# Kernel tuning notes

Hardware: AMD Instinct MI355X
Metric: run time of the kernel (lower is better)

The kernel has to match this reference:

```python
import jax, jax.numpy as jnp
from jax import lax

D_MODEL = 1024
BATCH = 8
SEQ = 2048
DEPTH = 2

GRID_W = 64
CTX_LEN = 256
RET_HEADS = 4
RET_DIM = 64
RET_W = RET_HEADS * RET_DIM
RET_CHUNK = 128
MLA_HEADS = 8
MLA_NOPE = 64
MLA_ROPE = 32
MLA_V = 64
MLA_Q_RANK = 256
MLA_KV_RANK = 128
MLA_W = MLA_HEADS * MLA_V
POOL_GROUPS = 4
POOL_WINDOWS = (2, 4, 8, 16)
POOL_W = D_MODEL - RET_W - MLA_W
POOL_GDIM = POOL_W // POOL_GROUPS
MIX_W = RET_W + MLA_W + POOL_W
IN_SIZES = (RET_W, RET_W, RET_W, RET_W, MLA_Q_RANK, MLA_KV_RANK, MLA_ROPE, POOL_W)
IN_W = sum(IN_SIZES)
D_FF = 4 * D_MODEL
Q_BLOCK = 128
ROPE_BASE = 10000.0
EPS = 1e-6


def rmsnorm(x, g):
    xf = x.astype(jnp.float32)
    y = xf * lax.rsqrt(jnp.mean(xf * xf, axis=-1, keepdims=True) + EPS)
    return (y * g.astype(jnp.float32)).astype(x.dtype)


def modulate(h, shift, scale):
    return h * (1.0 + scale) + shift


def head_norm(o):
    of = o.astype(jnp.float32)
    mu = jnp.mean(of, axis=-1, keepdims=True)
    var = jnp.mean(jnp.square(of - mu), axis=-1, keepdims=True)
    return (of - mu) * lax.rsqrt(var + EPS)


def flip(a):
    return jnp.flip(a, axis=1)


def split_proj(p):
    idx, acc = [], 0
    for s in IN_SIZES[:-1]:
        acc += s
        idx.append(acc)
    return jnp.split(p, idx, axis=-1)


def axial_rope_tables(length, dim):
    rows = length // GRID_W
    row = jnp.repeat(jnp.arange(rows), GRID_W).astype(jnp.float32)
    col = jnp.tile(jnp.arange(GRID_W), rows).astype(jnp.float32)
    n_freq = dim // 4
    inv = ROPE_BASE ** (-jnp.arange(n_freq, dtype=jnp.float32) / n_freq)
    ang = jnp.concatenate([row[:, None] * inv, col[:, None] * inv], axis=-1)
    return jnp.cos(ang), jnp.sin(ang)


def apply_rope(x, cos, sin):
    shape = (x.shape[1],) + (1,) * (x.ndim - 3) + (cos.shape[-1],)
    cos = cos.reshape(shape).astype(x.dtype)
    sin = sin.reshape(shape).astype(x.dtype)
    x1, x2 = jnp.split(x, 2, axis=-1)
    return jnp.concatenate([x1 * cos - x2 * sin, x1 * sin + x2 * cos], axis=-1)


def ret_states(k, v, log_g, s0):
    B, L, H, dk = k.shape
    n = L // RET_CHUNK
    kc = k.reshape(B, n, RET_CHUNK, H, dk)
    vc = v.reshape(B, n, RET_CHUNK, H, -1)
    pos = jnp.arange(RET_CHUNK, dtype=jnp.float32)
    w_k = jnp.exp(log_g[:, None] * (RET_CHUNK - 1.0 - pos)[None, :])
    u = jnp.einsum('bnjhd,hj,bnjhe->nbhde', kc, w_k, vc)
    g_chunk = jnp.exp(log_g * RET_CHUNK)[None, :, None, None]

    def step(s, u_c):
        return g_chunk * s + u_c, s

    s_fin, s_start = lax.scan(step, s0, u)
    return jnp.moveaxis(s_start, 0, 1), s_fin


def ret_outputs(q, k, v, log_g, s_start, inclusive):
    B, L, H, dk = q.shape
    n = L // RET_CHUNK
    qc = q.reshape(B, n, RET_CHUNK, H, dk)
    kc = k.reshape(B, n, RET_CHUNK, H, dk)
    vc = v.reshape(B, n, RET_CHUNK, H, -1)
    pos = jnp.arange(RET_CHUNK, dtype=jnp.float32)
    diff = pos[:, None] - pos[None, :]
    mask = (diff >= 0) if inclusive else (diff > 0)
    d_in = jnp.where(mask[None], jnp.exp(log_g[:, None, None] * jnp.where(mask, diff, 0.0)[None]), 0.0)
    s = jnp.einsum('bnihd,bnjhd->bnhij', qc, kc) * d_in
    o = jnp.einsum('bnhij,bnjhe->bnihe', s, vc)
    w_q = jnp.exp(log_g[:, None] * (pos + 1.0)[None, :])
    o = o + jnp.einsum('bnihd,hi,bnhde->bnihe', qc, w_q, s_start)
    return o.reshape(B, L, H, -1)


def retention_bidir(q, k, v, lg, s0_f, s0_b):
    st_f, fin_f = ret_states(k, v, lg[0], s0_f)
    qb, kb, vb = flip(q), flip(k), flip(v)
    st_b, fin_b = ret_states(kb, vb, lg[1], s0_b)
    o = ret_outputs(q, k, v, lg[0], st_f, True) + flip(ret_outputs(qb, kb, vb, lg[1], st_b, False))
    return o, fin_f, fin_b


def retention_out(o, g):
    B, L = o.shape[:2]
    return jax.nn.silu(g) * head_norm(o).reshape(B, L, RET_W).astype(g.dtype)


def mla_q(cq, q_norm, w_uq):
    B, L, _ = cq.shape
    q = (rmsnorm(cq, q_norm) @ w_uq).reshape(B, L, MLA_HEADS, MLA_NOPE + MLA_ROPE)
    return q[..., :MLA_NOPE], q[..., MLA_NOPE:]


def mla_kv(ckv, kv_norm, w_ukv):
    B, L, _ = ckv.shape
    kv = (rmsnorm(ckv, kv_norm) @ w_ukv).reshape(B, L, MLA_HEADS, MLA_NOPE + MLA_V)
    return kv[..., :MLA_NOPE], kv[..., MLA_NOPE:]


def mla_attend(q_nope, q_pe, k_nope, k_pe, v):
    scale = (MLA_NOPE + MLA_ROPE) ** -0.5
    s = (jnp.einsum('bqhd,bkhd->bhqk', q_nope, k_nope)
         + jnp.einsum('bqhr,bkr->bhqk', q_pe, k_pe)) * scale
    p = jax.nn.softmax(s.astype(jnp.float32), axis=-1).astype(v.dtype)
    return jnp.einsum('bhqk,bkhe->bqhe', p, v)


def blocked_attend(q_nope, q_pe, k_nope, k_pe, v):
    B, L, H, _ = q_nope.shape
    nb = L // Q_BLOCK
    qn = jnp.moveaxis(q_nope.reshape(B, nb, Q_BLOCK, H, -1), 1, 0)
    qp = jnp.moveaxis(q_pe.reshape(B, nb, Q_BLOCK, H, -1), 1, 0)
    o = lax.map(lambda a: mla_attend(a[0], a[1], k_nope, k_pe, v), (qn, qp))
    return jnp.moveaxis(o, 0, 1).reshape(B, L, H, -1)


def pool_branch(u, w_pool, pool_scale):
    B, L, C = u.shape
    win = jnp.repeat(jnp.asarray(POOL_WINDOWS, jnp.int32), POOL_GDIM)
    t = jnp.arange(L, dtype=jnp.int32)[:, None]
    lo = jnp.clip(t - win // 2, 0, L)
    hi = jnp.clip(t - win // 2 + win, 0, L)
    cs = jnp.pad(jnp.cumsum(u.astype(jnp.float32), axis=1), ((0, 0), (1, 0), (0, 0)))
    tot = (jnp.take_along_axis(cs, jnp.broadcast_to(hi[None], (B, L, C)), axis=1)
           - jnp.take_along_axis(cs, jnp.broadcast_to(lo[None], (B, L, C)), axis=1))
    pooled = (tot / (hi - lo).astype(jnp.float32) - u.astype(jnp.float32)).astype(u.dtype)
    y = jnp.einsum('blgc,gcd->blgd', pooled.reshape(B, L, POOL_GROUPS, POOL_GDIM), w_pool)
    return y.reshape(B, L, C) * pool_scale


def token_mix(hx, hc, w_in, q_norm, w_uq, kv_norm, w_ukv, decay_logit, w_pool, pool_scale, w_out, need_ctx):
    B, L, _ = hx.shape
    rq_l, rk_l, rv_l, rg_l, cq_l, ckv_l, kpe_l, u_l = split_proj(hx @ w_in)
    rq_c, rk_c, rv_c, rg_c, cq_c, ckv_c, kpe_c, u_c = split_proj(hc @ w_in)

    def ret_heads(a):
        return a.reshape(a.shape[0], a.shape[1], RET_HEADS, RET_DIM)
    k_scale = RET_DIM ** -0.5
    cos_r, sin_r = axial_rope_tables(L, RET_DIM)
    ql = apply_rope(ret_heads(rq_l), cos_r, sin_r)
    kl = apply_rope(ret_heads(rk_l), cos_r, sin_r) * k_scale
    vl = ret_heads(rv_l)
    qc, kc, vc = ret_heads(rq_c), ret_heads(rk_c) * k_scale, ret_heads(rv_c)
    lg = jax.nn.log_sigmoid(decay_logit.astype(jnp.float32))
    s_zero = jnp.zeros((B, RET_HEADS, RET_DIM, RET_DIM), jnp.float32)
    if need_ctx:
        o_rc, fin_f, fin_b = retention_bidir(qc, kc, vc, lg, s_zero, s_zero)
    else:
        _, fin_f = ret_states(kc, vc, lg[0], s_zero)
        _, fin_b = ret_states(flip(kc), flip(vc), lg[1], s_zero)
    o_rl, _, _ = retention_bidir(ql, kl, vl, lg, fin_f, fin_b)
    ret_l = retention_out(o_rl, rg_l)

    cos_m, sin_m = axial_rope_tables(L, MLA_ROPE)
    qn_l, qp_l = mla_q(cq_l, q_norm, w_uq)
    qp_l = apply_rope(qp_l, cos_m, sin_m)
    kn_l, v_l = mla_kv(ckv_l, kv_norm, w_ukv)
    kpe_l = apply_rope(kpe_l, cos_m, sin_m)
    kn_c, v_c = mla_kv(ckv_c, kv_norm, w_ukv)
    kn_all = jnp.concatenate([kn_c, kn_l], axis=1)
    kpe_all = jnp.concatenate([kpe_c, kpe_l], axis=1)
    v_all = jnp.concatenate([v_c, v_l], axis=1)
    mla_l = blocked_attend(qn_l, qp_l, kn_all, kpe_all, v_all).reshape(B, L, MLA_W)

    pool_l = pool_branch(u_l, w_pool, pool_scale)

    out_l = jnp.concatenate([ret_l, mla_l, pool_l], axis=-1) @ w_out
    if not need_ctx:
        return out_l, None
    Lc = hc.shape[1]
    qn_c, qp_c = mla_q(cq_c, q_norm, w_uq)
    mla_c = mla_attend(qn_c, qp_c, kn_c, kpe_c, v_c).reshape(B, Lc, MLA_W)
    out_c = jnp.concatenate([retention_out(o_rc, rg_c), mla_c, pool_branch(u_c, w_pool, pool_scale)], axis=-1) @ w_out
    return out_l, out_c


def sq_relu_mlp(h, w1, w2):
    return jnp.square(jax.nn.relu(h @ w1)) @ w2


def setup_inputs(seed: int = 0) -> dict:
    key = jax.random.key(seed)
    ks = jax.random.split(key, 20)
    f32 = jnp.float32

    def nrm(k, shape, fan_in):
        return jax.random.normal(k, shape, f32) * (fan_in ** -0.5)

    def gain(k, shape):
        return 1.0 + 0.02 * jax.random.normal(k, shape, f32)

    base = 1.0 - 2.0 ** (-5.0 - jnp.arange(RET_HEADS, dtype=f32))
    logit = jnp.log(base) - jnp.log1p(-base)
    ret_decay_logit = jnp.broadcast_to(logit, (DEPTH, 2, RET_HEADS)) + 0.1 * jax.random.normal(ks[12], (DEPTH, 2, RET_HEADS), f32)
    return {
        "x": jax.random.normal(ks[0], (BATCH, SEQ, D_MODEL), f32),
        "c": jax.random.normal(ks[1], (BATCH, D_MODEL), f32),
        "ctx": jax.random.normal(ks[2], (BATCH, CTX_LEN, D_MODEL), f32),
        "c_ctx": jax.random.normal(ks[3], (D_MODEL,), f32),
        "w_ada": nrm(ks[4], (DEPTH, D_MODEL, 6 * D_MODEL), D_MODEL),
        "b_ada": 0.01 * jax.random.normal(ks[5], (DEPTH, 6 * D_MODEL), f32),
        "norm_mix": gain(ks[6], (DEPTH, D_MODEL)),
        "w_in": nrm(ks[7], (DEPTH, D_MODEL, IN_W), D_MODEL),
        "q_norm": gain(ks[8], (DEPTH, MLA_Q_RANK)),
        "w_uq": nrm(ks[9], (DEPTH, MLA_Q_RANK, MLA_HEADS * (MLA_NOPE + MLA_ROPE)), MLA_Q_RANK),
        "kv_norm": gain(ks[10], (DEPTH, MLA_KV_RANK)),
        "w_ukv": nrm(ks[11], (DEPTH, MLA_KV_RANK, MLA_HEADS * (MLA_NOPE + MLA_V)), MLA_KV_RANK),
        "ret_decay_logit": ret_decay_logit,
        "w_pool": nrm(ks[13], (DEPTH, POOL_GROUPS, POOL_GDIM, POOL_GDIM), POOL_GDIM),
        "pool_scale": 1.0 + 0.1 * jax.random.normal(ks[14], (DEPTH, POOL_W), f32),
        "w_out": nrm(ks[15], (DEPTH, MIX_W, D_MODEL), MIX_W),
        "norm_mlp": gain(ks[16], (DEPTH, D_MODEL)),
        "w_ff1": nrm(ks[17], (DEPTH, D_MODEL, D_FF), D_MODEL),
        "w_ff2": nrm(ks[18], (DEPTH, D_FF, D_MODEL), D_FF),
        "norm_final": gain(ks[19], (D_MODEL,)),
    }


def reference(x, c, ctx, c_ctx, w_ada, b_ada, norm_mix, w_in, q_norm, w_uq, kv_norm, w_ukv,
              ret_decay_logit, w_pool, pool_scale, w_out, norm_mlp, w_ff1, w_ff2, norm_final):
    h = ctx
    for l in range(DEPTH):
        last = l == DEPTH - 1
        mod_x = (jax.nn.silu(c) @ w_ada[l] + b_ada[l])[:, None, :]
        mod_c = jax.nn.silu(c_ctx) @ w_ada[l] + b_ada[l]
        sh1, sc1, g1, sh2, sc2, g2 = jnp.split(mod_x, 6, axis=-1)
        csh1, csc1, cg1, csh2, csc2, cg2 = jnp.split(mod_c, 6, axis=-1)

        hx = modulate(rmsnorm(x, norm_mix[l]), sh1, sc1)
# ... rest of the reference not shown
```

## Files before the change

kernel.hip:

```cpp
#include <hip/hip_runtime.h>
#include <hip/hip_cooperative_groups.h>
#include <cstdio>
#include <cstdint>
namespace cg = cooperative_groups;

#define LAS __attribute__((address_space(3)))
typedef unsigned short bf16_t;
typedef short bf16x8 __attribute__((ext_vector_type(8)));
typedef float f32x4 __attribute__((ext_vector_type(4)));
typedef float f32x16 __attribute__((ext_vector_type(16)));
typedef unsigned u32x4 __attribute__((ext_vector_type(4)));
typedef unsigned u32x2 __attribute__((ext_vector_type(2)));

constexpr int D = 1024, NB = 8, SEQ = 2048, CTX = 256;
constexpr int ML = NB * SEQ;
constexpr int MC = NB * CTX;
constexpr int MT = ML + MC;
constexpr int FF = 4096, INW = 1696, NIN = 1536;
constexpr float EPS = 1e-6f;
constexpr float QSCALE = 0.10206207261596575f * 1.4426950408889634f;

constexpr size_t MiB = 1u << 20;
constexpr size_t WS_WIN = 0;
constexpr size_t WS_WUQ = 7 * MiB;
// ... 526 lines not shown
    int row = row_lo + fresh_bx() * 8 + wave; const int step = G * 8;
    f32x4 v[4], vn[4], vnn[4], c1[4], c1n[4], c1nn[4], c0[4], c0n[4], c0nn[4], g4[4];
#pragma unroll
    for (int j = 0; j < 4; ++j) g4[j] = *(const __attribute__((address_space(1))) f32x4*)(gain + (64 * j + lane) * 4);
#define NORM_LD(dst_, sc_, sh_, r_) do { if ((r_) < nrows) { const float* src_ = (r_) < ML ? src_lat + (size_t)(r_) * D : src_ctx + (size_t)((r_) - ML) * D; \
        const float* mr_ = mod + (size_t)((r_) < ML ? ((r_) >> 11) : 8) * 6144; \
        _Pragma("unroll") for (int j_ = 0; j_ < 4; ++j_) { dst_[j_] = *(const __attribute__((address_space(1))) f32x4*)(src_ + (64 * j_ + lane) * 4); \
            sc_[j_] = *(const __attribute__((address_space(1))) f32x4*)(mr_ + sc_off + (64 * j_ + lane) * 4); sh_[j_] = *(const __attribute__((address_space(1))) f32x4*)(mr_ + sh_off + (64 * j_ + lane) * 4); } } } while (0)
    NORM_LD(v, c1, c0, row); NORM_LD(vn, c1n, c0n, row + step);
    while (row < nrows) {
        NORM_LD(vnn, c1nn, c0nn, row + 2 * step);
        const bool lat = row < ML;
        float ss = 0.f;
#pragma unroll
        for (int j = 0; j < 4; ++j) {
            if (part && !lat) {
#pragma unroll
                for (int ks = 0; ks < 4; ++ks) v[j] += *(const f32x4*)(part + ((size_t)ks * MC + (row - ML)) * D + (64 * j + lane) * 4);
                *(f32x4*)(src_ctx + (size_t)(row - ML) * D + (64 * j + lane) * 4) = v[j];
            }
            ss += (v[j][0] * v[j][0] + v[j][1] * v[j][1]) + (v[j][2] * v[j][2] + v[j][3] * v[j][3]);
        }
        const float rstd = rsqrtf(wave_sum(ss) * (1.f / D) + EPS);
#pragma unroll
        for (int j = 0; j < 4; ++j) {
            const int c = (64 * j + lane) * 4;
            const f32x4 y = v[j] * rstd * g4[j] * (c1[j] + 1.f) + c0[j];
            u32x2 w; w.x = cvt_pk_bf16(y[0], y[1]); w.y = cvt_pk_bf16(y[2], y[3]);
            *(u32x2*)(dst + (size_t)row * D + c) = w;
        }
#pragma unroll
        for (int j = 0; j < 4; ++j) { v[j] = vn[j]; vn[j] = vnn[j]; c1[j] = c1n[j]; c1n[j] = c1nn[j]; c0[j] = c0n[j]; c0n[j] = c0nn[j]; }
        row += step;
    }
#undef NORM_LD
}

__device__ __forceinline__ bf16x8 pack8(const float* p) {
    u32x4 w; w.x = cvt_pk_bf16(p[0], p[1]); w.y = cvt_pk_bf16(p[2], p[3]); w.z = cvt_pk_bf16(p[4], p[5]); w.w = cvt_pk_bf16(p[6], p[7]);
    return __builtin_bit_cast(bf16x8, w);
}
__device__ __forceinline__ bf16x8 ldv8(const LAS unsigned char* p0, const LAS unsigned char* p1) {
    const u32x2 lo = *(const LAS u32x2*)p0, hi = *(const LAS u32x2*)p1;
    u32x4 w; w.x = lo.x; w.y = lo.y; w.z = hi.x; w.w = hi.y; return __builtin_bit_cast(bf16x8, w);
}

constexpr int KSTR_R = 144, KBUF_R = 64 * KSTR_R;
__device__ __forceinline__ void ret_unit(LAS unsigned char* lds, const bf16_t* RQ, const bf16_t* RK, const bf16_t* RVT, const bf16_t* RG, bf16_t* MIX,
                                         int b, int h, int qb, bool ctxq, float lf, float lb, int tid, int wave, int lane) {
    const int q = lane & 31, hi = lane >> 5;
    const int nct = ctxq ? 0 : 4, ntile = ctxq ? 4 : 36;
    const int ctxbase = ML + b * CTX, selfbase = ctxq ? ctxbase : b * SEQ;
    const int tq = qb * 256 + wave * 32 + q, qrow = selfbase + tq;
    bf16x8 qf[4];
#pragma unroll
    for (int ks = 0; ks < 4; ++ks) qf[ks] = *(const bf16x8*)(RQ + (size_t)qrow * 256 + h * 64 + ks * 16 + hi * 8);
    f32x16 o0, o1;
#pragma unroll
    for (int r = 0; r < 16; ++r) { o0[r] = 0.f; o1[r] = 0.f; }
    float cf[2][16], cb[2][16];
#pragma unroll
    for (int kb = 0; kb < 2; ++kb)
#pragma unroll
        for (int r = 0; r < 16; ++r) { const int key = 32 * kb + (r & 3) + 8 * (r >> 2) + 4 * hi; cf[kb][r] = fexp2(lf * (float)(63 - key)); cb[kb][r] = fexp2(lb * (float)key); }
    LAS unsigned char* Kt = lds; LAS unsigned char* Vt = lds + 2 * KBUF_R;
    const int lrow = tid >> 3, lpart = tid & 7;
    u32x4 kreg, vreg;
    { const int r0 = nct ? ctxbase : selfbase;
      kreg = gld16(RK + (size_t)(r0 + lrow) * 256 + h * 64 + lpart * 8); vreg = gld16(RVT + (size_t)(h * 64 + lrow) * MT + r0 + lpart * 8); }
#pragma unroll 1
    for (int kt = 0; kt < ntile; ++kt) {
        const int buf = kt & 1;
        *(LAS u32x4*)(Kt + buf * KBUF_R + lrow * KSTR_R + lpart * 16) = kreg; *(LAS u32x4*)(Vt + buf * KBUF_R + lrow * KSTR_R + lpart * 16) = vreg;
        __syncthreads();
        if (kt + 1 < ntile) { const int k1 = kt + 1; const int r0 = k1 < nct ? ctxbase + 64 * k1 : selfbase + 64 * (k1 - nct);
            kreg = gld16(RK + (size_t)(r0 + lrow) * 256 + h * 64 + lpart * 8); vreg = gld16(RVT + (size_t)(h * 64 + lrow) * MT + r0 + lpart * 8); }
        const LAS unsigned char* kb_ = Kt + buf * KBUF_R; const LAS unsigned char* vb_ = Vt + buf * KBUF_R;
        const bool isctx = kt < nct;
        const int kpos0 = isctx ? 64 * kt : 64 * (kt - nct);
        const int tw0 = qb * 256 + wave * 32;
        const bool fwd = isctx || (kpos0 + 63 <= tw0), bwd = isctx || (kpos0 > tw0 + 31), diag = !(fwd || bwd);
        const float rf = fwd ? fexp2(lf * (float)(tq - kpos0 - 63 + (isctx ? 256 : 0))) : 0.f;
        const float rb = bwd ? fexp2(lb * (float)(kpos0 - tq + (isctx ? 2048 : 0))) : 0.f;
#pragma unroll
        for (int kb = 0; kb < 2; ++kb) {
            f32x16 s;
#pragma unroll
            for (int r = 0; r < 16; ++r) s[r] = 0.f;
#pragma unroll
            for (int ks = 0; ks < 4; ++ks) { const bf16x8 af = *(const LAS bf16x8*)(kb_ + (32 * kb + q) * KSTR_R + (ks * 16 + hi * 8) * 2); s = __builtin_amdgcn_mfma_f32_32x32x16_bf16(af, qf[ks], s, 0, 0, 0); }
            float pv[16];
            if (diag) {
#pragma unroll
                for (int r = 0; r < 16; ++r) {
                    const int key = kpos0 + 32 * kb + (r & 3) + 8 * (r >> 2) + 4 * hi;
                    const int dd = tq - key;
                    pv[r] = s[r] * fexp2((dd >= 0 ? lf : -lb) * (float)dd);
                }
            } else {
#pragma unroll
                for (int r = 0; r < 16; ++r) pv[r] = s[r] * (rf * cf[kb][r] + rb * cb[kb][r]);
            }
            const bf16x8 pa0 = pack8(pv), pa1 = pack8(pv + 8);
#pragma unroll
            for (int sl = 0; sl < 2; ++sl) {
                const int base = 32 * kb + 16 * sl + 4 * hi;
                const bf16x8 v0 = ldv8(vb_ + q * KSTR_R + base * 2, vb_ + q * KSTR_R + (base + 8) * 2);
                const bf16x8 v1 = ldv8(vb_ + (32 + q) * KSTR_R + base * 2, vb_ + (32 + q) * KSTR_R + (base + 8) * 2);
                o0 = __builtin_amdgcn_mfma_f32_32x32x16_bf16(v0, sl ? pa1 : pa0, o0, 0, 0, 0);
                o1 = __builtin_amdgcn_mfma_f32_32x32x16_bf16(v1, sl ? pa1 : pa0, o1, 0, 0, 0);
            }
        }
    }
    __syncthreads();
    float sum = 0.f;
#pragma unroll
    for (int r = 0; r < 16; ++r) sum += o0[r] + o1[r];
    sum = xsum32(sum);
    const float mu = sum * (1.f / 64.f);
    float var = 0.f;
#pragma unroll
    for (int r = 0; r < 16; ++r) { const float a0 = o0[r] - mu, a1 = o1[r] - mu; var += a0 * a0 + a1 * a1; }
    var = xsum32(var);
    const float rs = rsqrtf(var * (1.f / 64.f) + EPS);
    LAS unsigned char* stg = lds + wave * 4608;
#pragma unroll
    for (int db = 0; db < 2; ++db)
#pragma unroll
        for (int rg = 0; rg < 4; ++rg) {
            const int d0 = 32 * db + 8 * rg + 4 * hi;
            const u32x2 g2 = *(const u32x2*)(RG + (size_t)qrow * 256 + h * 64 + d0);
            float y[4];
#pragma unroll
            for (int e = 0; e < 4; ++e) y[e] = ((db ? o1[4 * rg + e] : o0[4 * rg + e]) - mu) * rs;
            y[0] *= bf_lo(g2.x); y[1] *= bf_hi(g2.x); y[2] *= bf_lo(g2.y); y[3] *= bf_hi(g2.y);
            u32x2 w; w.x = cvt_pk_bf16(y[0], y[1]); w.y = cvt_pk_bf16(y[2], y[3]);
            *(LAS u32x2*)(stg + q * 136 + d0 * 2) = w;
        }
    asm volatile("s_waitcnt lgkmcnt(0)" ::: "memory");
    {
        const int rowb = selfbase + qb * 256 + wave * 32;
#pragma unroll
        for (int ps = 0; ps < 4; ++ps) {
            const int r = ps * 8 + (lane >> 3), ch = lane & 7;
            const u32x2 lo = *(const LAS u32x2*)(stg + r * 136 + ch * 16), hi2 = *(const LAS u32x2*)(stg + r * 136 + ch * 16 + 8);
            u32x4 w; w.x = lo.x; w.y = lo.y; w.z = hi2.x; w.w = hi2.y;
            *(u32x4*)(MIX + (size_t)(rowb + r) * D + h * 64 + ch * 8) = w;
        }
    }
    __syncthreads();
}

constexpr int KSTR_A = 208, KBUF_A = 64 * KSTR_A, VSTR_A = 144, VBUF_A = 64 * VSTR_A;
__device__ __forceinline__ void attn_tile(const LAS unsigned char* kb_, const LAS unsigned char* vb_, const bf16x8 (&qf)[6], f32x16& o0, f32x16& o1, float& mrun, float& lsum, int q, int hi) {
    f32x16 s0, s1;
#pragma unroll
    for (int r = 0; r < 16; ++r) { s0[r] = 0.f; s1[r] = 0.f; }
#pragma unroll
    for (int ks = 0; ks < 6; ++ks) {
        const bf16x8 a0 = *(const LAS bf16x8*)(kb_ + q * KSTR_A + (ks * 16 + hi * 8) * 2);
        const bf16x8 a1 = *(const LAS bf16x8*)(kb_ + (32 + q) * KSTR_A + (ks * 16 + hi * 8) * 2);
        s0 = __builtin_amdgcn_mfma_f32_32x32x16_bf16(a0, qf[ks], s0, 0, 0, 0);
        s1 = __builtin_amdgcn_mfma_f32_32x32x16_bf16(a1, qf[ks], s1, 0, 0, 0);
    }
    float mx = s0[0];
#pragma unroll
    for (int r = 1; r < 16; ++r) mx = fmaxf(mx, s0[r]);
#pragma unroll
    for (int r = 0; r < 16; ++r) mx = fmaxf(mx, s1[r]);
    mx = xmax32(mx);
    const float mnew = fmaxf(mrun, mx), alpha = fexp2(mrun - mnew);
    mrun = mnew;
    float p0[16], p1[16]; float rsum = 0.f;
#pragma unroll
    for (int r = 0; r < 16; ++r) { p0[r] = fexp2(s0[r] - mnew); p1[r] = fexp2(s1[r] - mnew); rsum += p0[r] + p1[r]; }
    lsum = lsum * alpha + rsum;
#pragma unroll
    for (int r = 0; r < 16; ++r) { o0[r] *= alpha; o1[r] *= alpha; }
#pragma unroll
    for (int kb = 0; kb < 2; ++kb) {
        const bf16x8 pa0 = pack8(kb ? p1 : p0), pa1 = pack8((kb ? p1 : p0) + 8);
#pragma unroll
        for (int sl = 0; sl < 2; ++sl) {
            const int base = 32 * kb + 16 * sl + 4 * hi;
            const bf16x8 v0 = ldv8(vb_ + q * VSTR_A + base * 2, vb_ + q * VSTR_A + (base + 8) * 2);
            const bf16x8 v1 = ldv8(vb_ + (32 + q) * VSTR_A + base * 2, vb_ + (32 + q) * VSTR_A + (base + 8) * 2);
            o0 = __builtin_amdgcn_mfma_f32_32x32x16_bf16(v0, sl ? pa1 : pa0, o0, 0, 0, 0);
            o1 = __builtin_amdgcn_mfma_f32_32x32x16_bf16(v1, sl ? pa1 : pa0, o1, 0, 0, 0);
        }
    }
}
__device__ __forceinline__ void attn_unit(LAS unsigned char* lds, const bf16_t* Q, const bf16_t* KN, const bf16_t* CKV, const bf16_t* VT, bf16_t* MIX,
                                          int b, int h, int qb, bool ctxq, int tid, int wave, int lane) {
    const int q = lane & 31, hi = lane >> 5;
    const int nct = ctxq ? 0 : 4, ntile = ctxq ? 4 : 36;
    const int ctxbase = ML + b * CTX, selfbase = ctxq ? ctxbase : b * SEQ;
    const int qrow = selfbase + qb * 256 + wave * 32 + q;
    bf16x8 qf[6];
#pragma unroll
    for (int ks = 0; ks < 6; ++ks) qf[ks] = *(const bf16x8*)(Q + (size_t)qrow * 768 + h * 96 + ks * 16 + hi * 8);
    f32x16 o0, o1;
#pragma unroll
    for (int r = 0; r < 16; ++r) { o0[r] = 0.f; o1[r] = 0.f; }
    float mrun = -1e30f, lsum = 0.f;
    LAS unsigned char* Kt = lds; LAS unsigned char* Vt = lds + 2 * KBUF_A;
    const int lrow = tid >> 3, lpart = tid & 7, prow = (tid & 255) >> 2, ppart = tid & 3;
    const bool pth = tid < 256;
    const bf16_t* kp = KN + (size_t)lrow * 512 + h * 64 + lpart * 8;
    const bf16_t* pp = CKV + (size_t)prow * 256 + 128 + ppart * 8;
    const bf16_t* vp = VT + (size_t)(h * 64 + lrow) * MT + lpart * 8;
    LAS unsigned char* kw = Kt + lrow * KSTR_A + lpart * 16; LAS unsigned char* pw = Kt + prow * KSTR_A + 128 + ppart * 16; LAS unsigned char* vw = Vt + lrow * VSTR_A + lpart * 16;
#define ATT_ROW0(k1) ((k1) < nct ? ctxbase + 64 * (k1) : selfbase + 64 * ((k1) - nct))
    u32x4 kA, pA, vA, kB, pB, vB;
    { const int r0 = ATT_ROW0(0); kA = gld16(kp + (size_t)r0 * 512); pA = gld16(pp + (size_t)r0 * 256); vA = gld16(vp + r0); }
    { const int r0 = ATT_ROW0(1); kB = gld16(kp + (size_t)r0 * 512); pB = gld16(pp + (size_t)r0 * 256); vB = gld16(vp + r0); }
#pragma unroll 1
    for (int kt = 0; kt < ntile; kt += 2) {
        *(LAS u32x4*)kw = kA; if (pth) *(LAS u32x4*)pw = pA; *(LAS u32x4*)vw = vA;
        __syncthreads();
        if (kt + 2 < ntile) { const int r0 = ATT_ROW0(kt + 2); kA = gld16(kp + (size_t)r0 * 512); pA = gld16(pp + (size_t)r0 * 256); vA = gld16(vp + r0); }
        attn_tile(Kt, Vt, qf, o0, o1, mrun, lsum, q, hi);
        *(LAS u32x4*)(kw + KBUF_A) = kB; if (pth) *(LAS u32x4*)(pw + KBUF_A) = pB; *(LAS u32x4*)(vw + VBUF_A) = vB;
        __syncthreads();
        if (kt + 3 < ntile) { const int r0 = ATT_ROW0(kt + 3); kB = gld16(kp + (size_t)r0 * 512); pB = gld16(pp + (size_t)r0 * 256); vB = gld16(vp + r0); }
        attn_tile(Kt + KBUF_A, Vt + VBUF_A, qf, o0, o1, mrun, lsum, q, hi);
    }
#undef ATT_ROW0
    __syncthreads();
    const float ltot = xsum32(lsum);
    const float inv = 1.f / ltot;
    LAS unsigned char* stg = lds + wave * 4608;
#pragma unroll
    for (int db = 0; db < 2; ++db)
#pragma unroll
        for (int rg = 0; rg < 4; ++rg) {
            const int d0 = 32 * db + 8 * rg + 4 * hi;
            float y[4];
#pragma unroll
            for (int e = 0; e < 4; ++e) y[e] = (db ? o1[4 * rg + e] : o0[4 * rg + e]) * inv;
            u32x2 w; w.x = cvt_pk_bf16(y[0], y[1]); w.y = cvt_pk_bf16(y[2], y[3]);
            *(LAS u32x2*)(stg + q * 136 + d0 * 2) = w;
        }
    asm volatile("s_waitcnt lgkmcnt(0)" ::: "memory");
    {
        const int rowb = selfbase + qb * 256 + wave * 32;
#pragma unroll
        for (int ps = 0; ps < 4; ++ps) {
            const int r = ps * 8 + (lane >> 3), ch = lane & 7;
            const u32x2 lo = *(const LAS u32x2*)(stg + r * 136 + ch * 16), hi2 = *(const LAS u32x2*)(stg + r * 136 + ch * 16 + 8);
            u32x4 w; w.x = lo.x; w.y = lo.y; w.z = hi2.x; w.w = hi2.y;
            *(u32x4*)(MIX + (size_t)(rowb + r) * D + 256 + h * 64 + ch * 8) = w;
        }
    }
    __syncthreads();
}

template <int W>
__device__ __forceinline__ void pool_rows(const bf16_t* U, bf16_t* MIX, int row, int c0) {
    int t, L;
    if (row < ML) { t = row & 2047; L = SEQ; } else { t = (row - ML) & 255; L = CTX; }
    const int base = row - t, lo = t - W / 2;
    u32x4 v[W];
#pragma unroll
    for (int k = 0; k < W; ++k) { int pos = lo + k; pos = pos < 0 ? 0 : (pos > L - 1 ? L - 1 : pos); v[k] = gld16(U + (size_t)(base + pos) * 256 + c0); }
    const u32x4 me = gld16(U + (size_t)row * 256 + c0);
    float s[8];
#pragma unroll
    for (int e = 0; e < 8; ++e) s[e] = 0.f;
#pragma unroll
    for (int k = 0; k < W; ++k) {
        const int pos = lo + k; const float m = (pos >= 0 && pos < L) ? 1.f : 0.f;
        s[0] += m * bf_lo(v[k].x); s[1] += m * bf_hi(v[k].x); s[2] += m * bf_lo(v[k].y); s[3] += m * bf_hi(v[k].y);
        s[4] += m * bf_lo(v[k].z); s[5] += m * bf_hi(v[k].z); s[6] += m * bf_lo(v[k].w); s[7] += m * bf_hi(v[k].w);
    }
    const int hi_ = (lo + W > L) ? L : lo + W, lo_ = lo < 0 ? 0 : lo;
    const float inv = 1.f / (float)(hi_ - lo_);
    float y[8];
    y[0] = s[0] * inv - bf_lo(me.x); y[1] = s[1] * inv - bf_hi(me.x); y[2] = s[2] * inv - bf_lo(me.y); y[3] = s[3] * inv - bf_hi(me.y);
    y[4] = s[4] * inv - bf_lo(me.z); y[5] = s[5] * inv - bf_hi(me.z); y[6] = s[6] * inv - bf_lo(me.w); y[7] = s[7] * inv - bf_hi(me.w);
    u32x4 o; o.x = cvt_pk_bf16(y[0], y[1]); o.y = cvt_pk_bf16(y[2], y[3]); o.z = cvt_pk_bf16(y[4], y[5]); o.w = cvt_pk_bf16(y[6], y[7]);
    *(u32x4*)(MIX + (size_t)row * D + 768 + c0) = o;
}
__device__ __forceinline__ void pool_phase(const bf16_t* U, bf16_t* MIX, int wave, int lane, int G) {
    constexpr int RB = MT / 8;
    for (int it = fresh_bx() * 8 + wave; it < 4 * RB; it += G * 8) {
        const int g = it / RB, rb = it - g * RB, row = rb * 8 + (lane >> 3), c0 = g * 64 + (lane & 7) * 8;
        if (g == 0) pool_rows<2>(U, MIX, row, c0);
        else if (g == 1) pool_rows<4>(U, MIX, row, c0);
        else if (g == 2) pool_rows<8>(U, MIX, row, c0);
        else pool_rows<16>(U, MIX, row, c0);
    }
}


#define XB_TMO      128
#define XB_XCNT(j)  (256  + 64 * (j))
#define XB_XSUB(j)  (1280 + 64 * (j))
#define XB_XGEN(j)  (2304 + 64 * (j))
#define XB_TOP      3328
#define XB_TOPGEN   3392
#define XCD_BAR_WORDS 3456
#define XB_SPIN_CAP (1u << 18)
__device__ __forceinline__ unsigned xb_ld(unsigned* p)              { return __hip_atomic_load(p, __ATOMIC_RELAXED, __HIP_MEMORY_SCOPE_AGENT); }
__device__ __forceinline__ unsigned xb_add(unsigned* p, unsigned v) { return __hip_atomic_fetch_add(p, v, __ATOMIC_RELAXED, __HIP_MEMORY_SCOPE_AGENT); }
__device__ __forceinline__ unsigned xb_xcc_id() { return (unsigned)__builtin_amdgcn_s_getreg((3 << 11) | 20) & 0xFu; }
#define XB_SPIN(cond, bar) do { unsigned _sp = 0; while (cond) { __builtin_amdgcn_s_sleep(1); \
    if ((++_sp & 255u) == 0u) { if (xb_ld(&(bar)[XB_TMO])) break; if (_sp > XB_SPIN_CAP) { atomicAdd(&(bar)[XB_TMO], 1u); break; } } } } while (0)
__device__ __forceinline__ void xcd_barrier_complete(unsigned* bar, unsigned x, unsigned G, unsigned& nloc, unsigned& nx) {
    unsigned sum, cnt, mine, sp = 0u;
    for (;;) {
        sum = 0u; cnt = 0u; mine = 0u;
#pragma unroll
        for (unsigned j = 0; j < 16; ++j) { const unsigned c = xb_ld(&bar[XB_XCNT(j)]); sum += c; cnt += (c > 0u) ? 1u : 0u; mine = (j == x) ? c : mine; }
        if (sum == G) break;
        __builtin_amdgcn_s_sleep(1);
        if ((++sp & 255u) == 0u) { if (xb_ld(&bar[XB_TMO])) break; if (sp > XB_SPIN_CAP) { atomicAdd(&bar[XB_TMO], 1u); break; } }
    }
    nloc = mine > 0u ? mine : 1u; nx = cnt > 0u ? cnt : 1u;
}
__device__ __forceinline__ void xcd_barrier(unsigned* bar, volatile LAS unsigned* st, unsigned G, bool first) {
    asm volatile("s_waitcnt vmcnt(0)" ::: "memory");
    __syncthreads();
    if (first) {
        __builtin_amdgcn_s_waitcnt(0);
        const unsigned x = xb_xcc_id();
        unsigned nloc = st[0], nx = st[1];
        if (nloc == 0u) { xcd_barrier_complete(bar, x, G, nloc, nx); st[0] = nloc; st[1] = nx; }
        const unsigned old = xb_add(&bar[XB_XSUB(x)], 1u);
        const unsigned gen = old / nloc;
        if (old + 1u == (gen + 1u) * nloc) {
            __builtin_amdgcn_fence(__ATOMIC_RELEASE, "agent");
            asm volatile("s_waitcnt vmcnt(0)" ::: "memory");
            const unsigned og = xb_add(&bar[XB_TOP], 1u);
            const unsigned tg = og / nx;
            if (og + 1u == (tg + 1u) * nx) xb_add(&bar[XB_TOPGEN], 1u);
            else XB_SPIN(xb_ld(&bar[XB_TOPGEN]) == tg, bar);
            __builtin_amdgcn_fence(__ATOMIC_ACQUIRE, "agent");
            xb_add(&bar[XB_XGEN(x)], 1u);
            asm volatile("s_waitcnt vmcnt(0)" ::: "memory");
        } else {
            XB_SPIN(xb_ld(&bar[XB_XGEN(x)]) == gen, bar);
            __builtin_amdgcn_fence(__ATOMIC_ACQUIRE, "agent");
            asm volatile("s_waitcnt vmcnt(0)" ::: "memory");
        }
    }
    __syncthreads();
}

#ifndef NSYNC
#define NSYNC 1
#endif
#define GSYNC() do { for (int s_ = 0; s_ < NSYNC; ++s_) xcd_barrier(WSP(unsigned, WS_BAR), bst, (unsigned)G, wave0 == 0 && fresh_lane() == 0); } while (0)
#define WSP(T, off) ((T*)(karg_ws() + (off)))
__global__ void __launch_bounds__(512, 2) mega_fwd(Params p) {
    extern __shared__ __attribute__((aligned(16))) unsigned char lds_raw[];
    LAS unsigned char* lds = (LAS unsigned char*)lds_raw;
    cg::grid_group grid = cg::this_grid();
    const int wave0 = __builtin_amdgcn_readfirstlane(threadIdx.x >> 6);
    int wave = wave0, lane = fresh_lane(), tid = wave * 64 + lane;
#define FRESH() do { lane = fresh_lane(); wave = wave0; tid = wave * 64 + lane; } while (0)
    constexpr int G = 256; const int bx0 = blockIdx.x; int bx = bx0;

    volatile LAS unsigned* bst = (volatile LAS unsigned*)(lds + 131072 + 64);
    if (tid == 0) { bst[0] = 0u; bst[1] = 0u; }
    if (bx == 0) { unsigned* bw = WSP(unsigned, WS_BAR); for (int i = tid; i < XCD_BAR_WORDS; i += 512) bw[i] = 0u; }
    for (int rep_ = 0; rep_ < NREP(0); ++rep_) { __syncthreads(); prologue(lds, tid, wave, lane, G); }
    grid.sync();
    if (wave0 == 0 && fresh_lane() == 0) (void)xb_add(&WSP(unsigned, WS_BAR)[XB_XCNT(xb_xcc_id())], 1u);

#pragma unroll 1
    for (int l = 0; l < 2; ++l) {
        bx = bx0; asm volatile("" : "+s"(bx));
        const bool last = (l == 1);
        const int Mx = last ? ML : MT;

        for (int rep_ = 0; rep_ < NREP(1); ++rep_) {
            FRESH();
            const float* xs_lat = l == 0 ? karg(0) : karg_out();
            if (l == 0) {
                norm_phase(xs_lat, (float*)karg(2), nullptr, karg(6) + l * D, WSP(float, WS_MOD) + (size_t)l * 9 * 6144, 0, 1024, WSP(bf16_t, WS_HX), 0, MT, wave, lane, G);
            } else {
                norm_phase(xs_lat, WSP(float, WS_H), WSP(float, WS_HX), karg(6) + l * D, WSP(float, WS_MOD) + (size_t)l * 9 * 6144, 0, 1024, WSP(bf16_t, WS_HX), ML, MT, wave, lane, G);
                GSYNC();
                FRESH();
                norm_phase(xs_lat, WSP(float, WS_H), nullptr, karg(6) + l * D, WSP(float, WS_MOD) + (size_t)l * 9 * 6144, 0, 1024, WSP(bf16_t, WS_HX), 0, ML, wave, lane, G);
            }
        }
        GSYNC();
        for (int rep_ = 0; rep_ < NREP(2); ++rep_) {
            if (RUN(13)) {
                const bf16_t* win = WSP(bf16_t, WS_WIN) + (size_t)l * 1792 * 1024;
                EpiArgs ea{}; ea.o0 = WSP(bf16_t, WS_RQ); ea.o1 = WSP(bf16_t, WS_RK); ea.o2 = WSP(bf16_t, WS_RG); ea.o3 = WSP(bf16_t, WS_CQ); ea.o4 = WSP(bf16_t, WS_U); ea.o5 = WSP(bf16_t, WS_CKV);
                ea.ssq_q = WSP(float, WS_SSQQ); ea.ssq_k = WSP(float, WS_SSQK);
                pg8::Gemm g{WSP(bf16_t, WS_HX), win, 1024, 1024, 1024}; pg8::StaticOrder S; S.init(MT, NIN, G, bx);
                Epi<EP_IN> E{ea};
                pg8::gemm_phase<Epi<EP_IN>, true>(lds, g, S, E, wave0);
            }
            if (RUN(14)) {
                const bf16_t* win = WSP(bf16_t, WS_WIN) + (size_t)l * 1792 * 1024;
                EpiArgs eb{}; eb.o0 = WSP(bf16_t, WS_RVT);
                pg8::Gemm g2{win + (size_t)1536 * 1024, WSP(bf16_t, WS_HX), 1024, 1024, 1024}; pg8::StaticOrder S2; S2.init(256, MT, G, (bx + G - 176) % G);
                Epi<EP_RVT> E2{eb};
                pg8::gemm_phase<Epi<EP_RVT>, true>(lds, g2, S2, E2, wave0);
            }
        }
        GSYNC();
        for (int rep_ = 0; rep_ < NREP(3); ++rep_) {
            if (RUN(8)) {
                EpiArgs ea{}; ea.o0 = WSP(bf16_t, WS_Q); ea.ssq_q = WSP(float, WS_SSQQ);
                pg8::Gemm g{WSP(bf16_t, WS_CQ), WSP(bf16_t, WS_WUQ) + (size_t)l * 768 * 256, 256, 256, 256}; pg8::StaticOrder S; S.init(Mx, 768, G, bx);
                Epi<EP_UPQ> E{ea};
                pg8::gemm_phase<Epi<EP_UPQ>, true>(lds, g, S, E, wave0);
            }
            if (RUN(9)) {
                EpiArgs eb{}; eb.o0 = WSP(bf16_t, WS_KN); eb.ssq_k = WSP(float, WS_SSQK);
                pg8::Gemm g2{WSP(bf16_t, WS_CKV), WSP(bf16_t, WS_WUKV) + (size_t)l * 1024 * 256, 256, 256, 256}; pg8::StaticOrder S2; S2.init(MT, 512, G, (bx + 40) % G);
                Epi<EP_UPK> E2{eb};
                pg8::gemm_phase<Epi<EP_UPK>, true>(lds, g2, S2, E2, wave0);
            }
            if (RUN(10)) {
                EpiArgs ec{}; ec.o0 = WSP(bf16_t, WS_VT); ec.ssq_k = WSP(float, WS_SSQK);
                pg8::Gemm g3{WSP(bf16_t, WS_WUKV) + (size_t)l * 1024 * 256 + (size_t)512 * 256, WSP(bf16_t, WS_CKV), 256, 256, 256}; pg8::StaticOrder S3; S3.init(512, MT, G, (bx + G - 104) % G);
                Epi<EP_VT> E3{ec};
                pg8::gemm_phase<Epi<EP_VT>, true>(lds, g3, S3, E3, wave0);
            }
            if (RUN(11)) {
                FRESH();
                const float* dl = karg(12) + l * 8;
                const int xcd = bx & 7, slot = bx >> 3;
                if (bx < 256) {
                    const int bh = xcd * 4 + (slot >> 3), qb = slot & 7, b = bh >> 2, h = bh & 3;
                    const float lf = -log1pf(expf(-dl[h])) * 1.4426950408889634f, lb = -log1pf(expf(-dl[4 + h])) * 1.4426950408889634f;
                    ret_unit(lds, WSP(bf16_t, WS_RQ), WSP(bf16_t, WS_RK), WSP(bf16_t, WS_RVT), WSP(bf16_t, WS_RG), WSP(bf16_t, WS_MIX), b, h, qb, false, lf, lb, tid, wave, lane);
                }
                if (!last && bx >= 128 && bx < 160) {
                    const int bh = bx - 128, b = bh >> 2, h = bh & 3;
                    const float lf = -log1pf(expf(-dl[h])) * 1.4426950408889634f, lb = -log1pf(expf(-dl[4 + h])) * 1.4426950408889634f;
                    ret_unit(lds, WSP(bf16_t, WS_RQ), WSP(bf16_t, WS_RK), WSP(bf16_t, WS_RVT), WSP(bf16_t, WS_RG), WSP(bf16_t, WS_MIX), b, h, 0, true, lf, lb, tid, wave, lane);
                }
            }
            if (RUN(12)) { FRESH(); pool_phase(WSP(bf16_t, WS_U), WSP(bf16_t, WS_MIX), wave, lane, G); }
        }
        GSYNC();
        for (int rep_ = 0; rep_ < NREP(4); ++rep_) {
            FRESH();
            const int xcd = bx & 7, slot = bx >> 3;
            if (bx < 256) {
#pragma unroll 1
                for (int rd = 0; rd < 2; ++rd) {
                    const int bh = rd * 32 + xcd * 4 + (slot >> 3), qb = slot & 7, b = bh >> 3, h = bh & 7;
                    attn_unit(lds, WSP(bf16_t, WS_Q), WSP(bf16_t, WS_KN), WSP(bf16_t, WS_CKV), WSP(bf16_t, WS_VT), WSP(bf16_t, WS_MIX), b, h, qb, false, tid, wave, lane);
                }
            }
            if (!last && bx < 64) attn_unit(lds, WSP(bf16_t, WS_Q), WSP(bf16_t, WS_KN), WSP(bf16_t, WS_CKV), WSP(bf16_t, WS_VT), WSP(bf16_t, WS_MIX), bx >> 3, bx & 7, 0, true, tid, wave, lane);
        }
        GSYNC();
        if (RUN(5)) {
            {
                EpiArgs ea{}; ea.xin_lat = l == 0 ? karg(0) : karg_out(); ea.xin_ctx = WSP(float, WS_H); ea.xout_lat = karg_out(); ea.xout_ctx = WSP(float, WS_H);
                ea.mod = WSP(float, WS_MOD) + (size_t)l * 9 * 6144;
                pg8::Gemm g{WSP(bf16_t, WS_MIX), WSP(bf16_t, WS_WOUT) + (size_t)l * 1024 * 1024, 1024, 1024, 1024}; pg8::StaticOrder S; S.init(ML, 1024, G, bx);
                Epi<EP_OUT> E{ea};
                pg8::gemm_phase<Epi<EP_OUT>, false>(lds, g, S, E, wave0);
            }
            if (!last) {
                const int ks = bx >> 5;
                EpiArgs ea{}; ea.xin_lat = karg_out(); ea.xin_ctx = WSP(float, WS_H); ea.xout_lat = karg_out(); ea.xout_ctx = WSP(float, WS_RQ) + (size_t)ks * MC * D;
                ea.mod = WSP(float, WS_MOD) + (size_t)l * 9 * 6144; ea.row_off = ML;
                pg8::Gemm g{WSP(bf16_t, WS_MIX) + (size_t)ML * 1024 + ks * 256, WSP(bf16_t, WS_WOUT) + (size_t)l * 1024 * 1024 + ks * 256, 1024, 1024, 256};
                pg8::StaticOrder S; S.init(MC, 1024, G, bx < 128 ? (bx & 31) : 255);
                Epi<EP_OUTA> E{ea};
                pg8::gemm_phase<Epi<EP_OUTA>, true>(lds, g, S, E, wave0);
            }
        }
        GSYNC();
        if (RUN(1)) {
            FRESH();
            norm_phase(karg_out(), WSP(float, WS_H), last ? nullptr : WSP(float, WS_RQ), karg(16) + l * D, WSP(float, WS_MOD) + (size_t)l * 9 * 6144, 3072, 4096, WSP(bf16_t, WS_HX), 0, Mx, wave, lane, G);
        }
        GSYNC();
        for (int rep_ = 0; rep_ < NREP(6); ++rep_) {
            EpiArgs ea{}; ea.o0 = WSP(bf16_t, WS_F);
            pg8::Gemm g{WSP(bf16_t, WS_HX), WSP(bf16_t, WS_WFF1) + (size_t)l * 4096 * 1024, 1024, 1024, 1024}; pg8::StaticOrder S; S.init(Mx, FF, G, bx);
            Epi<EP_FF1> E{ea};
            pg8::gemm_phase<Epi<EP_FF1>, true>(lds, g, S, E, wave0);
        }
        GSYNC();
        if (RUN(7)) {
            {
                EpiArgs ea{}; ea.xin_lat = karg_out(); ea.xin_ctx = WSP(float, WS_H); ea.xout_lat = karg_out(); ea.xout_ctx = WSP(float, WS_H);
                ea.mod = WSP(float, WS_MOD) + (size_t)l * 9 * 6144;
                pg8::Gemm g{WSP(bf16_t, WS_F), WSP(bf16_t, WS_WFF2) + (size_t)l * 1024 * 4096, 4096, 4096, 4096}; pg8::StaticOrder S; S.init(ML, 1024, G, bx);
                Epi<EP_FF2> E{ea};
                pg8::gemm_phase<Epi<EP_FF2>, false>(lds, g, S, E, wave0);
            }
            if (!last) {
                const int ks = bx >> 5;
                EpiArgs ea{}; ea.xin_lat = karg_out(); ea.xin_ctx = WSP(float, WS_H); ea.xout_lat = karg_out(); ea.xout_ctx = WSP(float, WS_HX) + (size_t)ks * MC * D;
                ea.mod = WSP(float, WS_MOD) + (size_t)l * 9 * 6144; ea.row_off = ML;
                pg8::Gemm g{WSP(bf16_t, WS_F) + (size_t)ML * 4096 + ks * 1024, WSP(bf16_t, WS_WFF2) + (size_t)l * 1024 * 4096 + ks * 1024, 4096, 4096, 1024};
                pg8::StaticOrder S; S.init(MC, 1024, G, bx < 128 ? (bx & 31) : 255);
                Epi<EP_FF2A> E{ea};
                pg8::gemm_phase<Epi<EP_FF2A>, true>(lds, g, S, E, wave0);
            }
        }
        GSYNC();
    }
    {
        FRESH();
        const float* gain = karg(19); float* outp = karg_out();
        int row = bx * 8 + wave; const int step = G * 8;
        f32x4 v[4], vn[4], vnn[4], g4[4];
#pragma unroll
        for (int j = 0; j < 4; ++j) g4[j] = *(const __attribute__((address_space(1))) f32x4*)(gain + (64 * j + lane) * 4);
#define FIN_LD(dst_, r_) do { if ((r_) < ML) { _Pragma("unroll") for (int j_ = 0; j_ < 4; ++j_) dst_[j_] = *(const __attribute__((address_space(1))) f32x4*)(outp + (size_t)(r_) * D + (64 * j_ + lane) * 4); } } while (0)
        FIN_LD(v, row); FIN_LD(vn, row + step);
        while (row < ML) {
            FIN_LD(vnn, row + 2 * step);
            float* xr = outp + (size_t)row * D;
            float ss = 0.f;
#pragma unroll
            for (int j = 0; j < 4; ++j) ss += (v[j][0] * v[j][0] + v[j][1] * v[j][1]) + (v[j][2] * v[j][2] + v[j][3] * v[j][3]);
            const float rstd = rsqrtf(wave_sum(ss) * (1.f / D) + EPS);
#pragma unroll
            for (int j = 0; j < 4; ++j) { const int c = (64 * j + lane) * 4; *(f32x4*)(xr + c) = v[j] * rstd * g4[j]; }
#pragma unroll
            for (int j = 0; j < 4; ++j) { v[j] = vn[j]; vn[j] = vnn[j]; }
            row += step;
        }
#undef FIN_LD
    }
}

extern "C" void kernel_launch(void* const* d_in, const int* in_sizes, int n_in, void* d_out, int out_size, void* d_ws, size_t ws_size, hipStream_t stream) {
    static int grid_blocks = 0;
    if (grid_blocks == 0) {
        if (n_in != 20 || ws_size < WS_END) { fprintf(stderr, "kernel_launch: unexpected inputs (n_in %d, ws %zu)\n", n_in, ws_size); grid_blocks = -1; return; }
        int dev = 0, cus = 0, per_cu = 0;
        hipGetDevice(&dev);
        hipDeviceGetAttribute(&cus, hipDeviceAttributeMultiprocessorCount, dev);
        if (hipFuncSetAttribute((const void*)mega_fwd, hipFuncAttributeMaxDynamicSharedMemorySize, LDS_BYTES) != hipSuccess) { fprintf(stderr, "kernel_launch: hipFuncSetAttribute failed\n"); grid_blocks = -1; return; }
        if (hipOccupancyMaxActiveBlocksPerMultiprocessor(&per_cu, (const void*)mega_fwd, 512, LDS_BYTES) != hipSuccess || per_cu < 1) { fprintf(stderr, "kernel_launch: occupancy query failed (%d)\n", per_cu); (void)hipGetLastError(); per_cu = 1; }
        grid_blocks = cus * (per_cu > 1 ? 1 : per_cu);
        if (grid_blocks < 256) { fprintf(stderr, "kernel_launch: needs 256 co-resident workgroups, device offers %d\n", grid_blocks); grid_blocks = -1; return; }
        grid_blocks = 256;
    }
    if (grid_blocks < 0) return;
    Params p{};
    for (int i = 0; i < 20; ++i) p.in[i] = (const float*)d_in[i];
    p.out = (float*)d_out; p.ws = (unsigned char*)d_ws;
    void* args[] = {&p};
    hipError_t e = hipLaunchCooperativeKernel((const void*)mega_fwd, dim3(grid_blocks), dim3(512), args, LDS_BYTES, stream);
    if (e != hipSuccess) fprintf(stderr, "cooperative launch failed: %s (grid %d)\n", hipGetErrorString(e), grid_blocks);
}
```

Before: 1.480 ms.

## Use lazy max rescaling in attention and flip gemm template flag for out/FF2

The attention tile now folds the negated running max into the MFMA accumulator init instead of zeroing it. It only rescales the output and row sum when a wave's new max exceeds the current reference by more than a threshold, in the style of FA-4 lazy rescaling. This removes a per-tile exp and the rescale multiplies in most tiles, at the cost of a wave-wide ballot branch and a bounded growth of unnormalised exponentials. Separately, the output-projection and FF2 gemm phases switch their boolean template parameter to true, changing whatever scheduling variant that flag selects.

```diff
diff --git a/kernel.hip b/kernel.hip
--- a/kernel.hip
+++ b/kernel.hip
@@ -702,16 +702,15 @@
 }
 
 constexpr int KSTR_A = 208, KBUF_A = 64 * KSTR_A, VSTR_A = 144, VBUF_A = 64 * VSTR_A;
-__device__ __forceinline__ void attn_tile(const LAS unsigned char* kb_, const LAS unsigned char* vb_, const bf16x8 (&qf)[6], f32x16& o0, f32x16& o1, float& mrun, float& lsum, int q, int hi) {
+constexpr float ATT_THR = 8.f;
+__device__ __forceinline__ void attn_tile(const LAS unsigned char* kb_, const LAS unsigned char* vb_, const bf16x8 (&qf)[6], f32x16& o0, f32x16& o1, f32x16& negm, float& lsum, bool first, int q, int hi) {
     f32x16 s0, s1;
-#pragma unroll
-    for (int r = 0; r < 16; ++r) { s0[r] = 0.f; s1[r] = 0.f; }
 #pragma unroll
     for (int ks = 0; ks < 6; ++ks) {
         const bf16x8 a0 = *(const LAS bf16x8*)(kb_ + q * KSTR_A + (ks * 16 + hi * 8) * 2);
         const bf16x8 a1 = *(const LAS bf16x8*)(kb_ + (32 + q) * KSTR_A + (ks * 16 + hi * 8) * 2);
-        s0 = __builtin_amdgcn_mfma_f32_32x32x16_bf16(a0, qf[ks], s0, 0, 0, 0);
-        s1 = __builtin_amdgcn_mfma_f32_32x32x16_bf16(a1, qf[ks], s1, 0, 0, 0);
+        if (ks == 0) { s0 = __builtin_amdgcn_mfma_f32_32x32x16_bf16(a0, qf[0], negm, 0, 0, 0); s1 = __builtin_amdgcn_mfma_f32_32x32x16_bf16(a1, qf[0], negm, 0, 0, 0); }
+        else { s0 = __builtin_amdgcn_mfma_f32_32x32x16_bf16(a0, qf[ks], s0, 0, 0, 0); s1 = __builtin_amdgcn_mfma_f32_32x32x16_bf16(a1, qf[ks], s1, 0, 0, 0); }
     }
     float mx = s0[0];
 #pragma unroll
@@ -719,14 +718,17 @@
 #pragma unroll
     for (int r = 0; r < 16; ++r) mx = fmaxf(mx, s1[r]);
     mx = xmax32(mx);
-    const float mnew = fmaxf(mrun, mx), alpha = fexp2(mrun - mnew);
-    mrun = mnew;
+    if (first || __builtin_amdgcn_ballot_w64(mx > ATT_THR) != 0ull) {
+        const float d = first ? mx : fmaxf(mx, 0.f);
+        const float alpha = first ? 0.f : fexp2(-d);
+#pragma unroll
+        for (int r = 0; r < 16; ++r) { o0[r] *= alpha; o1[r] *= alpha; s0[r] -= d; s1[r] -= d; negm[r] -= d; }
+        lsum *= alpha;
+    }
     float p0[16], p1[16]; float rsum = 0.f;
 #pragma unroll
-    for (int r = 0; r < 16; ++r) { p0[r] = fexp2(s0[r] - mnew); p1[r] = fexp2(s1[r] - mnew); rsum += p0[r] + p1[r]; }
-    lsum = lsum * alpha + rsum;
-#pragma unroll
-    for (int r = 0; r < 16; ++r) { o0[r] *= alpha; o1[r] *= alpha; }
+    for (int r = 0; r < 16; ++r) { p0[r] = fexp2(s0[r]); p1[r] = fexp2(s1[r]); rsum += p0[r] + p1[r]; }
+    lsum += rsum;
 #pragma unroll
     for (int kb = 0; kb < 2; ++kb) {
         const bf16x8 pa0 = pack8(kb ? p1 : p0), pa1 = pack8((kb ? p1 : p0) + 8);
@@ -752,7 +754,10 @@
     f32x16 o0, o1;
 #pragma unroll
     for (int r = 0; r < 16; ++r) { o0[r] = 0.f; o1[r] = 0.f; }
-    float mrun = -1e30f, lsum = 0.f;
+    float lsum = 0.f;
+    f32x16 negm;
+#pragma unroll
+    for (int r = 0; r < 16; ++r) negm[r] = 0.f;
     LAS unsigned char* Kt = lds; LAS unsigned char* Vt = lds + 2 * KBUF_A;
     const int lrow = tid >> 3, lpart = tid & 7, prow = (tid & 255) >> 2, ppart = tid & 3;
     const bool pth = tid < 256;
@@ -769,11 +774,11 @@
         *(LAS u32x4*)kw = kA; if (pth) *(LAS u32x4*)pw = pA; *(LAS u32x4*)vw = vA;
         __syncthreads();
         if (kt + 2 < ntile) { const int r0 = ATT_ROW0(kt + 2); kA = gld16(kp + (size_t)r0 * 512); pA = gld16(pp + (size_t)r0 * 256); vA = gld16(vp + r0); }
-        attn_tile(Kt, Vt, qf, o0, o1, mrun, lsum, q, hi);
+        attn_tile(Kt, Vt, qf, o0, o1, negm, lsum, kt == 0, q, hi);
         *(LAS u32x4*)(kw + KBUF_A) = kB; if (pth) *(LAS u32x4*)(pw + KBUF_A) = pB; *(LAS u32x4*)(vw + VBUF_A) = vB;
         __syncthreads();
         if (kt + 3 < ntile) { const int r0 = ATT_ROW0(kt + 3); kB = gld16(kp + (size_t)r0 * 512); pB = gld16(pp + (size_t)r0 * 256); vB = gld16(vp + r0); }
-        attn_tile(Kt + KBUF_A, Vt + VBUF_A, qf, o0, o1, mrun, lsum, q, hi);
+        attn_tile(Kt + KBUF_A, Vt + VBUF_A, qf, o0, o1, negm, lsum, false, q, hi);
     }
 #undef ATT_ROW0
     __syncthreads();
@@ -1011,7 +1016,7 @@
                 ea.mod = WSP(float, WS_MOD) + (size_t)l * 9 * 6144;
                 pg8::Gemm g{WSP(bf16_t, WS_MIX), WSP(bf16_t, WS_WOUT) + (size_t)l * 1024 * 1024, 1024, 1024, 1024}; pg8::StaticOrder S; S.init(ML, 1024, G, bx);
                 Epi<EP_OUT> E{ea};
-                pg8::gemm_phase<Epi<EP_OUT>, false>(lds, g, S, E, wave0);
+                pg8::gemm_phase<Epi<EP_OUT>, true>(lds, g, S, E, wave0);
             }
             if (!last) {
                 const int ks = bx >> 5;
@@ -1042,7 +1047,7 @@
                 ea.mod = WSP(float, WS_MOD) + (size_t)l * 9 * 6144;
                 pg8::Gemm g{WSP(bf16_t, WS_F), WSP(bf16_t, WS_WFF2) + (size_t)l * 1024 * 4096, 4096, 4096, 4096}; pg8::StaticOrder S; S.init(ML, 1024, G, bx);
                 Epi<EP_FF2> E{ea};
-                pg8::gemm_phase<Epi<EP_FF2>, false>(lds, g, S, E, wave0);
+                pg8::gemm_phase<Epi<EP_FF2>, true>(lds, g, S, E, wave0);
             }
             if (!last) {
                 const int ks = bx >> 5;
```

After: 1.457 ms. Within noise of the previous version (-1.5%).
